# Performance work log

Hardware: AMD Instinct MI355X
Metric: run time of the kernel (lower is better)

The kernel has to match this reference:

```python
import jax
import jax.numpy as jnp
from jax import lax


D_MODEL = 4096
BATCH = 2
SEQ = 8192
DEPTH = 2

HEAD_DIM = 128
MIX_WIDTH = D_MODEL
A_HEADS = MIX_WIDTH // (2 * HEAD_DIM)
B_HEADS = MIX_WIDTH // (2 * HEAD_DIM)
A_WIDTH = A_HEADS * HEAD_DIM
B_WIDTH = B_HEADS * HEAD_DIM
HGRN_CHUNK = 64
SB_Q_BLOCK = 128
NSA_HEADS = MIX_WIDTH // HEAD_DIM
NSA_KV_HEADS = 4
NSA_GROUP = NSA_HEADS // NSA_KV_HEADS
KV_WIDTH = NSA_KV_HEADS * HEAD_DIM
CMP_LEN = 32
CMP_STRIDE = 16
SLC_LEN = 64
SLC_TOP = 16
WINDOW = 512
NSA_Q_BLOCK = 64
N_MEM = 256
XA_HEADS = 4
XA_WIDTH = XA_HEADS * HEAD_DIM
D_FF = ((8 * D_MODEL // 3 + 255) // 256) * 256
CONV_W = 3
ROPE_THETA = 10000.0
DN_ALPHA = (2 * DEPTH) ** 0.25
DN_BETA = (8 * DEPTH) ** -0.25
N_EVEN = (DEPTH + 1) // 2
N_ODD = DEPTH // 2
LN_EPS = 1e-5
RMS_EPS = 1e-6
NEG_INF = -1e30
FORCE_SCORE = 1e9


def layer_norm(x, g, b):
    xf = x.astype(jnp.float32)
    mu = jnp.mean(xf, axis=-1, keepdims=True)
    var = jnp.mean(jnp.square(xf - mu), axis=-1, keepdims=True)
    y = (xf - mu) * lax.rsqrt(var + LN_EPS) * g.astype(jnp.float32) + b.astype(jnp.float32)
    return y.astype(x.dtype)


def rope(t, pos):
    half = t.shape[-1] // 2
    inv_freq = ROPE_THETA ** (-jnp.arange(half, dtype=jnp.float32) / half)
    ang = pos.astype(jnp.float32)[:, None] * inv_freq[None, :]
    cos = jnp.cos(ang)[None, :, None, :]
    sin = jnp.sin(ang)[None, :, None, :]
    tf = t.astype(jnp.float32)
    t1, t2 = tf[..., :half], tf[..., half:]
    return jnp.concatenate([t1 * cos - t2 * sin, t2 * cos + t1 * sin], axis=-1).astype(t.dtype)


def masked_softmax(s, mask):
    s = jnp.where(mask, s, NEG_INF)
    return jnp.where(mask, jax.nn.softmax(s, axis=-1), 0.0)


def hgrn2_chunked(q, f_logit, i, lb):
    B, S, H, Dk = q.shape
    Dv = i.shape[-1]
    C = HGRN_CHUNK
    NC = S // C
    zf = f_logit.astype(jnp.float32)
    log_f = jnp.log(lb + (1.0 - lb) * jax.nn.sigmoid(zf))
    k = (1.0 - lb) * jax.nn.sigmoid(-zf)

    def chunks(t):
        return t.reshape(B, NC, C, H, t.shape[-1]).transpose(1, 0, 3, 2, 4)

    qc = chunks(q.astype(jnp.float32))
    kc = chunks(k)
    vc = chunks(i.astype(jnp.float32))
    bc = jnp.cumsum(chunks(log_f), axis=3)
    causal = jnp.tril(jnp.ones((C, C), dtype=bool))[:, :, None]

    def step(state, inp):
        q_, k_, v_, b_ = inp
        diff = b_[:, :, :, None, :] - b_[:, :, None, :, :]
        decay = jnp.exp(jnp.where(causal, diff, -jnp.inf))
        scores = jnp.einsum('bhtd,bhtsd->bhts', q_, decay * k_[:, :, None, :, :])
        o = jnp.einsum('bhts,bhsv->bhtv', scores, v_)
        o = o + jnp.einsum('bhtd,bhdv->bhtv', q_ * jnp.exp(b_), state)
        b_last = b_[:, :, -1, :]
        k_dec = k_ * jnp.exp(b_last[:, :, None, :] - b_)
        state = state * jnp.exp(b_last)[..., None] + jnp.einsum('bhsd,bhsv->bhdv', k_dec, v_)
        return state, o

    state0 = jnp.zeros((B, H, Dk, Dv), jnp.float32)
    _, o = lax.scan(step, state0, (qc, kc, vc, bc))
    return o.transpose(1, 0, 3, 2, 4).reshape(B, S, H, Dv)


def stick_breaking_attention(q, k, v):
    B, S, H, Dh = q.shape
    nb = S // SB_Q_BLOCK
    scale = Dh ** -0.5
    key_pos = jnp.arange(S)
    qb = q.reshape(B, nb, SB_Q_BLOCK, H, Dh).transpose(1, 0, 3, 2, 4)

    def block(args):
        q_blk, bi = args
        z = jnp.einsum('bhqd,bshd->bhqs', q_blk, k, preferred_element_type=jnp.float32) * scale
        t = bi * SB_Q_BLOCK + jnp.arange(SB_Q_BLOCK)
        mask = key_pos[None, :] < t[:, None]
        log_1m = jnp.where(mask, jax.nn.log_sigmoid(-z), 0.0)
        rev = lax.cumsum(log_1m, axis=3, reverse=True) - log_1m
        w = jnp.where(mask, jnp.exp(jax.nn.log_sigmoid(z) + rev), 0.0)
        return jnp.einsum('bhqs,bshd->bqhd', w.astype(v.dtype), v)

    out = lax.map(block, (qb, jnp.arange(nb)))
    return out.transpose(1, 0, 2, 3, 4).reshape(B, S, H, Dh)


def hgrn_stickbreak_mixer(h, w_in, lb, norm_w, w_out):
    B, S, _ = h.shape
    proj = h @ w_in
    cuts = [A_WIDTH, 2 * A_WIDTH, 3 * A_WIDTH, 4 * A_WIDTH, 4 * A_WIDTH + B_WIDTH, 4 * A_WIDTH + 2 * B_WIDTH]
    a_q, a_f, a_i, a_g, b_q, b_k, b_v = jnp.split(proj, cuts, axis=-1)

    def heads(t, n):
        return t.reshape(B, S, n, HEAD_DIM)

    o_a = hgrn2_chunked(heads(a_q, A_HEADS), heads(a_f, A_HEADS), heads(a_i, A_HEADS),
                        lb.reshape(A_HEADS, HEAD_DIM))
    gate = jax.nn.silu(heads(a_g, A_HEADS).astype(jnp.float32))
    o_a = o_a * lax.rsqrt(jnp.mean(jnp.square(o_a), axis=-1, keepdims=True) + RMS_EPS) \
        * norm_w.astype(jnp.float32) * gate
    o_b = stick_breaking_attention(heads(b_q, B_HEADS), heads(b_k, B_HEADS), heads(b_v, B_HEADS))
    o = jnp.concatenate([o_a.astype(h.dtype).reshape(B, S, A_WIDTH), o_b.reshape(B, S, B_WIDTH)], axis=-1)
    return o @ w_out


def compress_blocks(t, pos_emb, w1, w2, n_cmp):
    idx = jnp.arange(n_cmp)[:, None] * CMP_STRIDE + jnp.arange(CMP_LEN)[None, :]
    blocks = t[:, idx] + pos_emb[None, None, :, None, :]
    hid = jax.nn.gelu(jnp.einsum('bnlgd,lde->bnge', blocks, w1), approximate=False)
    return jnp.einsum('bnge,ef->bngf', hid, w2)


def nsa_mixer(h, w_in, cmp_pos, cmp_w1, cmp_w2, w_out, pos):
    B, S, _ = h.shape
    G, R, Dh = NSA_KV_HEADS, NSA_GROUP, HEAD_DIM
    scale = Dh ** -0.5
    proj = h @ w_in
    q_w = NSA_HEADS * Dh
    cuts = [q_w + j * KV_WIDTH for j in range(7)]
    q, kc, vc, ks, vs, kw, vw, gl = jnp.split(proj, cuts, axis=-1)
    q = q.reshape(B, S, NSA_HEADS, Dh)
    q_nope = q.reshape(B, S, G, R, Dh)
    q_rot = rope(q, pos).reshape(B, S, G, R, Dh)
    kc, vc, ks, vs, kw, vw = [t.reshape(B, S, G, Dh) for t in (kc, vc, ks, vs, kw, vw)]
    ks = rope(ks, pos)
    kw = rope(kw, pos)
    gates = jax.nn.sigmoid(gl.astype(jnp.float32)).reshape(B, S, G, R, 3)

    n_cmp = (S - CMP_LEN) // CMP_STRIDE + 1
    k_cmp = compress_blocks(kc, cmp_pos[0], cmp_w1[0], cmp_w2[0], n_cmp)
    v_cmp = compress_blocks(vc, cmp_pos[1], cmp_w1[1], cmp_w2[1], n_cmp)
    cmp_start = jnp.arange(n_cmp) * CMP_STRIDE
    cmp_end = cmp_start + CMP_LEN - 1
    n_slc = S // SLC_LEN
    n_top = min(SLC_TOP, n_slc)
    slc_start = jnp.arange(n_slc) * SLC_LEN
    overlap = ((cmp_start[:, None] < slc_start[None, :] + SLC_LEN)
               & (cmp_start[:, None] + CMP_LEN > slc_start[None, :])).astype(jnp.float32)
    k_blocks = ks.reshape(B, n_slc, SLC_LEN, G, Dh).transpose(0, 3, 1, 2, 4)
    v_blocks = vs.reshape(B, n_slc, SLC_LEN, G, Dh).transpose(0, 3, 1, 2, 4)
    b_ix = jnp.arange(B)[:, None, None, None]
    g_ix = jnp.arange(G)[None, :, None, None]
    kw_pad = jnp.pad(kw, ((0, 0), (WINDOW, 0), (0, 0), (0, 0)))
    vw_pad = jnp.pad(vw, ((0, 0), (WINDOW, 0), (0, 0), (0, 0)))
    QB = NSA_Q_BLOCK
    nb = S // QB

    def block(bi):
        q0 = bi * QB
        t = q0 + jnp.arange(QB)
        qr = lax.dynamic_slice_in_dim(q_rot, q0, QB, axis=1)
        qn = lax.dynamic_slice_in_dim(q_nope, q0, QB, axis=1)
        gt = lax.dynamic_slice_in_dim(gates, q0, QB, axis=1)
        s_c = jnp.einsum('bqgrd,bngd->bgrqn', qn, k_cmp, preferred_element_type=jnp.float32) * scale
        p_c = masked_softmax(s_c, cmp_end[None, :] <= t[:, None])
        o_c = jnp.einsum('bgrqn,bngd->bqgrd', p_c.astype(v_cmp.dtype), v_cmp)
        imp = jnp.einsum('bgrqn,nj->bgqj', p_c, overlap)
        cur = t // SLC_LEN
        j = jnp.arange(n_slc)
        forced = (j[None, :] == 0) | (j[None, :] == cur[:, None]) | (j[None, :] == cur[:, None] - 1)
        allowed = j[None, :] * SLC_LEN <= t[:, None]
        score = jnp.where(forced, FORCE_SCORE, jnp.where(allowed, imp, -1.0))
        _, idx = lax.top_k(score, n_top)
        k_sel = k_blocks[b_ix, g_ix, idx]
        v_sel = v_blocks[b_ix, g_ix, idx]
        tok = idx[..., None] * SLC_LEN + jnp.arange(SLC_LEN)
        smask = (tok <= t[None, None, :, None, None]).reshape(B, G, 1, QB, n_top * SLC_LEN)
        s_s = jnp.einsum('bqgrd,bgqkld->bgrqkl', qr, k_sel, preferred_element_type=jnp.float32) * scale
        p_s = masked_softmax(s_s.reshape(B, G, R, QB, n_top * SLC_LEN), smask)
        o_s = jnp.einsum('bgrqkl,bgqkld->bqgrd',
                         p_s.reshape(B, G, R, QB, n_top, SLC_LEN).astype(v_sel.dtype), v_sel)
        kwb = lax.dynamic_slice_in_dim(kw_pad, q0, QB + WINDOW, axis=1)
        vwb = lax.dynamic_slice_in_dim(vw_pad, q0, QB + WINDOW, axis=1)
        kp = q0 - WINDOW + jnp.arange(QB + WINDOW)
        wmask = (kp[None, :] >= 0) & (kp[None, :] <= t[:, None]) & (kp[None, :] > t[:, None] - WINDOW)
        s_w = jnp.einsum('bqgrd,bkgd->bgrqk', qr, kwb, preferred_element_type=jnp.float32) * scale
        p_w = masked_softmax(s_w, wmask)
        o_w = jnp.einsum('bgrqk,bkgd->bqgrd', p_w.astype(vwb.dtype), vwb)
        out = gt[..., 0:1] * o_c + gt[..., 1:2] * o_s + gt[..., 2:3] * o_w
        return out.astype(h.dtype)

    o = lax.map(block, jnp.arange(nb))
    o = o.transpose(1, 0, 2, 3, 4, 5).reshape(B, S, NSA_HEADS * Dh)
    return o @ w_out


def memory_cross_attention(h, mem, w_q, w_kv, w_o):
    B, S, _ = h.shape
    q = (h @ w_q).reshape(B, S, XA_HEADS, HEAD_DIM)
    kv = (mem @ w_kv).reshape(mem.shape[0], mem.shape[1], 2, XA_HEADS, HEAD_DIM)
    k, v = kv[:, :, 0], kv[:, :, 1]
    s = jnp.einsum('bshd,bmhd->bhsm', q, k, preferred_element_type=jnp.float32) * HEAD_DIM ** -0.5
    p = jax.nn.softmax(s, axis=-1)
    o = jnp.einsum('bhsm,bmhd->bshd', p.astype(v.dtype), v).reshape(B, S, XA_WIDTH)
    return o @ w_o


def conv_glu_ffn(h, w_up, conv_w, w_down):
    S = h.shape[1]
    a, u = jnp.split(h @ w_up, 2, axis=-1)
    a_pad = jnp.pad(a, ((0, 0), (CONV_W - 1, 0), (0, 0)))
    c = conv_w[CONV_W - 1] * a
    for tap in range(CONV_W - 1):
        c = c + conv_w[tap] * a_pad[:, tap:tap + S]
    return (jax.nn.gelu(c, approximate=False) * u) @ w_down


# ... rest of the reference not shown
```

## Files before the change

### kernel.hip

```cpp
#include <hip/hip_runtime.h>
#include <cstdio>
#include <cstdint>
namespace pg8 {
#define PG8_LAS __attribute__((address_space(3)))
typedef unsigned short bf16_t;
typedef short bf16x8 __attribute__((ext_vector_type(8)));
typedef float f32x4 __attribute__((ext_vector_type(4)));
typedef unsigned u32x4 __attribute__((ext_vector_type(4)));
constexpr int BM = 256, BK = 64, HALF = 128, HTB = HALF * BK * 2  , STAGE_BYTES = 8 * HTB, NXCD = 8, WGM = 8;

__host__ __device__ __forceinline__ int lds_byte(int r, int c) { const int st = (r >> 4) * 2 + (c >> 5), rr = r & 15, cc = c & 31, ob = rr * 64 + cc * 2; return st * 1024 + (ob ^ (((ob >> 9) & 1) << 5)); }
__host__ __device__ __forceinline__ void stage_rc(int b, int& R, int& C) { const int st = b / 1024, sb = b % 1024, swz = sb ^ (((sb >> 9) & 1) << 5); R = (st >> 1) * 16 + swz / 64; C = (st & 1) * 32 + (swz % 64) / 2; }
__host__ __device__ __forceinline__ int perm32(int rho) { const int n = rho >> 4, i = rho & 15; return 8 * (i >> 2) + 4 * n + (i & 3); }

struct Unit { int pm, pn; };
struct Gemm { const bf16_t* A; const bf16_t* Bt; int M, N, K; };

struct StaticOrder {
    int nM, nN, nwg, G, c;
    __host__ __device__ void init(int M, int N, int G_, int c_) { nM = M / BM; nN = N / BM; nwg = nM * nN; G = G_; c = c_; }
    __host__ __device__ bool next(int i, Unit& u) const {
        const long L = (long)i * G + c; if (L >= nwg) return false;
        int wgid = (int)L; { const int q = nwg / NXCD, r = nwg % NXCD, xcd = wgid % NXCD, off = wgid / NXCD; wgid = (xcd < r ? xcd * (q + 1) : r * (q + 1) + (xcd - r) * q) + off; }
        const int nig = WGM * nN, gid = wgid / nig, fm = gid * WGM, gsz = (nM - fm) < WGM ? (nM - fm) : WGM;
// ... 59 lines not shown
};
struct RangeOrder {
    int nM, nN, ntot, c0, nw, c;
    __host__ __device__ void init(int M, int N, int c0_, int nw_, int c_) { nM = M / BM; nN = N / BM; ntot = nM * nN; c0 = c0_; nw = nw_; c = c_; }
    __host__ __device__ bool next(int i, Unit& u) const {
        if (c < c0 || c >= c0 + nw) return false;
        const int L = i * nw + (c - c0); if (L >= ntot) return false;
        u.pm = L / nN; u.pn = L % nN; return true;
    }
    __device__ __forceinline__ void a_ready(const Unit&) const {}
    __device__ __forceinline__ void done(const Unit&) const {}
};

struct ZeroOrder : StaticOrder {
    __host__ __device__ bool next(int i, Unit& u) const { const bool r = StaticOrder::next(i, u); u.pm = 0; u.pn = 0; return r; }
};
template <class Epi, class Sched, bool ALIGN_EPI = false, bool SP2 = false>
__device__ __forceinline__ void gemm_phase(PG8_LAS unsigned char* lds, const Gemm g, const Sched& S, const Epi& E) {
    int tid_l = threadIdx.x; asm volatile("" : "+v"(tid_l)); const int tid = tid_l, wid = __builtin_amdgcn_readfirstlane(tid >> 6), lane = tid & 63, wr = wid >> 2, wc = wid & 3, fr = lane & 15, fq = lane >> 4;
    const int K = g.K, nt = K / BK;
    unsigned voffA[2], voffB[2];
#pragma unroll
    for (int i = 0; i < 2; ++i) { int R, C; stage_rc(tid * 16 + i * 8192, R, C); const int Rb = Epi::PERM ? ((R & ~31) + perm32(R & 31)) : R;
        voffA[i] = (unsigned)(R * K + C) * 2u; voffB[i] = (unsigned)(Rb * K + C) * 2u; }
    const size_t kstep = (size_t)(BK * 2);
    const size_t hstep = (size_t)HALF * K * 2;
    const size_t tstep = 2 * hstep;
    const unsigned ldsw = (unsigned)wid * 1024u;
    const int aoff = lds_byte(wr * 64 + fr, fq * 8), boff = lds_byte(wc * 32 + fr, fq * 8);
#define PG8_SA(b, h) (((b) * 2 + (h)) * HTB)
// ... 132 lines not shown
constexpr size_t WS_W_DOWN = WS_W_UP + 344 * MiB;
constexpr size_t WS_W_C1 = WS_W_DOWN + 172 * MiB;
constexpr size_t WS_W_C2 = WS_W_C1 + 2 * MiB;
constexpr size_t WS_MEMB = WS_W_C2 + 1 * MiB;
constexpr size_t WS_HB = WS_MEMB + 4 * MiB;
constexpr size_t WS_Y = WS_HB + 128 * MiB;
constexpr size_t WS_BIG = WS_Y + 256 * MiB;
constexpr size_t WS_G = WS_BIG + 688 * MiB;
constexpr size_t WS_O = WS_G + 344 * MiB;
constexpr size_t WS_MISC = WS_O + 128 * MiB;
constexpr size_t WS_END = WS_MISC + 64 * MiB;
constexpr size_t WS_XQ = WS_MISC;
constexpr size_t WS_XO = WS_MISC + 16 * MiB;
constexpr size_t WS_XKV = WS_MISC + 32 * MiB;
constexpr size_t WS_LB = WS_MISC + 34 * MiB;
constexpr size_t WS_PROJ0 = WS_BIG;
constexpr size_t WS_SPREV = WS_BIG + 448 * MiB;
constexpr size_t WS_QT = WS_G;
constexpr size_t WS_OINTRA = WS_G + 64 * MiB;
constexpr size_t WS_DEC = WS_G + 192 * MiB;
constexpr size_t WS_DS = WS_Y;
constexpr size_t WS_PROJ1 = WS_BIG;
constexpr size_t WS_QROT = WS_BIG + 232 * MiB;
constexpr size_t WS_KSROT = WS_BIG + 360 * MiB;
constexpr size_t WS_KWROT = WS_BIG + 376 * MiB;
constexpr size_t WS_KCMP = WS_BIG + 392 * MiB;
constexpr size_t WS_VCMP = WS_BIG + 393 * MiB;
constexpr size_t WS_OVL = WS_BIG + 394 * MiB;
constexpr size_t WS_SEL = WS_BIG + 395 * MiB;
constexpr size_t WS_IMP = WS_Y;
constexpr size_t WS_O32 = WS_G;
static_assert(WS_SPREV + 128 * MiB <= WS_G && WS_DEC + 2 * MiB <= WS_O && WS_SEL + MiB <= WS_G, "ws map");
constexpr int CW_TMO = 0, CW_CODE = 1;
constexpr int CW_BAR = 4096;
constexpr int RING_OFF = 0, RING_BYTES = 131072;
constexpr int LDSCTL_OFF = RING_BYTES, MISC_OFF = LDSCTL_OFF + 320;
constexpr int LDS_BYTES = 147456;
static_assert(MISC_OFF + 128 <= LDS_BYTES, "LDS map");

#define GAS __attribute__((address_space(1)))
#define LAS __attribute__((address_space(3)))
typedef unsigned short bf16;
typedef unsigned v4u __attribute__((ext_vector_type(4)));
typedef unsigned v2u __attribute__((ext_vector_type(2)));
typedef float f32x4 __attribute__((ext_vector_type(4)));
// ... 245 lines not shown
        transpose_mat(F, A.in[IN_XA_WKV] + (size_t)l * DM * 2 * XW, DM, 2 * XW, (bf16*)(ws + WS_W_XKV) + (size_t)l * 2 * XW * DM);
        transpose_mat(F, A.in[IN_XA_WO] + (size_t)l * XW * DM, XW, DM, (bf16*)(ws + WS_W_XO) + (size_t)l * DM * XW);
        transpose_mat(F, A.in[IN_FFN_UP] + (size_t)l * DM * DFF2, DM, DFF2, (bf16*)(ws + WS_W_UP) + (size_t)l * DFF2 * DM);
        transpose_mat(F, A.in[IN_FFN_DOWN] + (size_t)l * DFF * DM, DFF, DM, (bf16*)(ws + WS_W_DOWN) + (size_t)l * DM * DFF);
        transpose_mat(F, A.in[IN_NSA_CMP_W1] + (size_t)l * 32 * HD * HD, 32 * HD, HD, (bf16*)(ws + WS_W_C1) + (size_t)l * HD * 32 * HD);
        transpose_mat(F, A.in[IN_NSA_CMP_W2] + (size_t)l * HD * HD, HD, HD, (bf16*)(ws + WS_W_C2) + (size_t)l * HD * HD);
    }
    cvt_flat(F, A.in[IN_X], (bf16*)(ws + WS_HB), (long)MTOK * DM / 8);
    cvt_flat(F, A.in[IN_MEM], (bf16*)(ws + WS_MEMB), (long)BATCH * NMEM * DM / 8);
    { v4u z = {0u, 0u, 0u, 0u}; v4u* p = (v4u*)((bf16*)(ws + WS_W_NSAIN) + (size_t)NSA_IN * DM); const long n = (long)(NSA_INP - NSA_IN) * DM / 8;
      for (long i = (long)F.bid * NTHR + F.tid; i < n; i += (long)F.G * NTHR) p[i] = z; }
    { const float* lbp = A.in[IN_HGRN_LB]; float* lbo = (float*)(ws + WS_LB);
      for (int i = F.bid * NTHR + F.tid; i < A_W; i += F.G * NTHR) { const float a = lbp[i], b = lbp[A_W + i], m = fmaxf(a, b), ea = __expf(a - m), eb = __expf(b - m); lbo[i] = ea / (ea + eb); } }
}

__device__ __forceinline__ void ln_phase(Frame& F, const float* Y, const float* g, const float* b, float* h32, bf16* hb) {
    const int gw = F.bid * NWAVES + F.wave, NGW = F.G * NWAVES;
    for (int m = gw; m < MTOK; m += NGW) {
        const f32x4* yr = (const f32x4*)(Y + (size_t)m * DM) + F.lane;
        f32x4 v[16]; float s = 0.f;
#pragma unroll
        for (int j = 0; j < 16; ++j) { v[j] = yr[64 * j]; s += (v[j].x + v[j].y) + (v[j].z + v[j].w); }
        const float mean = wave_sum(s) * (1.f / DM); float s2 = 0.f;
#pragma unroll
        for (int j = 0; j < 16; ++j) { v[j] = v[j] - mean; s2 += (v[j].x * v[j].x + v[j].y * v[j].y) + (v[j].z * v[j].z + v[j].w * v[j].w); }
        const float rstd = 1.f / sqrtf(wave_sum(s2) * (1.f / DM) + LN_EPS);
        f32x4* o4 = (f32x4*)(h32 + (size_t)m * DM) + F.lane; v2u* o2 = (v2u*)(hb + (size_t)m * DM) + F.lane;
        const f32x4* g4 = (const f32x4*)g + F.lane; const f32x4* b4 = (const f32x4*)b + F.lane;
#pragma unroll
        for (int j = 0; j < 16; ++j) { const f32x4 r = v[j] * rstd * g4[64 * j] + b4[64 * j]; o4[64 * j] = r; v2u w; w.x = pk2(r.x, r.y); w.y = pk2(r.z, r.w); o2[64 * j] = w; }
    }
}

__device__ __forceinline__ void convglu_phase(Frame& F, const bf16* UP, const float* cw, bf16* Gm) {
    constexpr int NCG = DFF / 8, RB = 16, NRB = MTOK / RB;
    const long nitems = (long)NCG * NRB;
    for (long it = (long)F.bid * NTHR + F.tid; it < nitems; it += (long)F.G * NTHR) {
        const int cg = (int)(it % NCG), rb = (int)(it / NCG), c0 = cg * 8, t0 = rb * RB;
        float w0[8], w1[8], w2[8];
#pragma unroll
        for (int j = 0; j < 8; ++j) { w0[j] = cw[c0 + j]; w1[j] = cw[DFF + c0 + j]; w2[j] = cw[2 * DFF + c0 + j]; }
        float am2[8], am1[8];
        if ((t0 & (SEQ - 1)) == 0) {
#pragma unroll
            for (int j = 0; j < 8; ++j) { am2[j] = 0.f; am1[j] = 0.f; }
// ... 316 lines not shown
          const v4u x0 = *(const v4u*)src, x1 = *(const v4u*)(src + 8), x2 = *(const v4u*)(src + 16), x3 = *(const v4u*)(src + 24);
          LAS v4u* dst = (LAS v4u*)(lds + CM_B + f * 272 + ch * 2); dst[0] = x0; dst[1] = x1; dst[2] = x2; dst[3] = x3; }
        LDS_WAIT(); __syncthreads();
        bf16* outp = which ? VCMP : KCMP;
#pragma unroll
        for (int k = 0; k < 4; ++k) { const int tau = wid + 8 * k, ni = tau >> 3, fi = tau & 7;
            const f32x4 a2 = mma_tile<128>(lds + CM_H + ni * 16 * 272, 272, lds + CM_B + fi * 16 * 272, 272, fr, fq);
#pragma unroll
            for (int i = 0; i < 4; ++i) { const int n = nt * 64 + 16 * ni + 4 * fq + i;
                outp[(((size_t)b * NCMPP + n) * NSA_G + g) * HD + 16 * fi + fr] = (n < NCMP) ? (bf16)f2bf(a2[i]) : (bf16)0u; } }
        LDS_WAIT(); __syncthreads();
    }
}
__device__ __forceinline__ unsigned pick4(const unsigned (&a)[4], int i) { return i == 0 ? a[0] : (i == 1 ? a[1] : (i == 2 ? a[2] : a[3])); }
template <int MODE>
__device__ __forceinline__ void nsa_attn_phase(Frame& F, const bf16* P1, const bf16* Qsrc, const bf16* Ksrc, const bf16* Vsrc, const unsigned* SEL, float* O32, float* IMP, bf16* Ob) {
    const int tid = F.tid, wid = F.wave, lane = F.lane, r32 = lane & 31, hi = lane >> 5;
    LAS char* lds = (LAS char*)F.lds;
    LAS float* wsc = (LAS float*)(lds + ATT_WS_OFF + wid * 256);
    const int vb0 = (int)(uintptr_t)(lds + ATT_V_OFF) + v_rd_base(lane);
    KVDma dm; kv_dma_init(dm, MODE <= 1 ? NSA_G * HD : KVW, MODE == 0 ? NSA_G * HD : (MODE == 1 ? NSLC : NSA_INP), wid, lane);
    constexpr int NTB = SEQ / 32, NU = BATCH * NSA_G * NTB;
    for (int rd = 0; ; ++rd) {
        const int idx = (rd & 1) ? rd * F.G + (F.G - 1 - F.bid) : rd * F.G + F.bid;
        if (rd * F.G >= NU) break;
        if (idx >= NU) continue;
        const int tb = NTB - 1 - idx / (BATCH * NSA_G), bg = idx % (BATCH * NSA_G), g = bg % NSA_G, b = bg / NSA_G;
        const size_t rowb = (size_t)b * SEQ; const int t0 = tb * 32;
        const int t = (MODE == 2) ? t0 + 4 * wid + (r32 >> 3) : t0 + r32, head = (MODE == 2) ? g * NSA_R + (r32 & 7) : g * NSA_R + wid;
        const bf16* Kh; const bf16* Vh; long ldk, ldv; int jlo, jhi;
        if (MODE <= 1) { Kh = Ksrc + ((size_t)b * NCMPP * NSA_G + g) * HD; ldk = NSA_G * HD; jlo = 0; jhi = (t0 >> 4) >> 6;
// ... 61 lines not shown
#pragma unroll
                for (int d0 = 0; d0 < 4; ++d0) *(LAS float*)(lds + ((wid * 32 + orow) * 128 + d0 * 32 + r32) * 4) = o[d0][r] * fc[r]; }
            LDS_WAIT(); __syncthreads();
            { const int tok = tid >> 4, j8 = (tid & 15) * 8; f32x4 s0 = {0.f, 0.f, 0.f, 0.f}, s1 = {0.f, 0.f, 0.f, 0.f};
#pragma unroll
              for (int w = 0; w < 8; ++w) { const LAS f32x4* pp = (const LAS f32x4*)(lds + ((w * 32 + tok) * 128 + j8) * 4); s0 += pp[0]; s1 += pp[1]; }
              f32x4* dst = (f32x4*)(IMP + ((rowb + t0 + tok) * NSA_G + g) * NSLC + j8); dst[0] = s0; dst[1] = s1; }
            LDS_WAIT(); __syncthreads();
        } else {
#pragma unroll
            for (int r = 0; r < 16; ++r) { const int orow = crow(r, hi); const float fc = wsc[32 + orow];
                const size_t off = (MODE == 2) ? (rowb + t0 + 4 * wid + (orow >> 3)) * DM + (g * NSA_R + (orow & 7)) * HD + r32 : (rowb + t0 + orow) * DM + head * HD + r32;
#pragma unroll
                for (int d0 = 0; d0 < 4; ++d0) {
                    if (MODE == 0) O32[off + d0 * 32] = o[d0][r] * fc;
                    else if (MODE == 2) O32[off + d0 * 32] += o[d0][r] * fc;
                    else Ob[off + d0 * 32] = (bf16)f2bf(O32[off + d0 * 32] + o[d0][r] * fc); } }
            LDS_WAIT();
        }
    }
}
__device__ __forceinline__ void nsa_topk_phase(Frame& F, const float* IMP, unsigned* SEL) {
    LAS float* sc = (LAS float*)(F.lds + F.wave * 1024);
    const int gw = F.bid * NWAVES + F.wave, NGW = F.G * NWAVES, lane = F.lane;
    for (int it = gw; it < MTOK * NSA_G; it += NGW) {
        const int m = it / NSA_G, t = m & (SEQ - 1), cur = t >> 6;
        const float* ip = IMP + (size_t)it * NSLC;
        const float a0 = ip[lane], a1 = ip[64 + lane];
        sc[lane] = a0; sc[64 + lane] = a1; LDS_WAIT();
        const int j0 = lane, j1 = lane + 64;
        const bool f0 = (j0 == 0) || (j0 == cur) || (j0 == cur - 1), f1 = (j1 == cur) || (j1 == cur - 1);
// ... 20 lines not shown
            for (long i = (long)F.bid * NTHR + F.tid; i < n; i += (long)F.G * NTHR) p[i] = z; } PH_END
#define MIXER0_PHASES \
    PH_BEGIN REP(10) hgrn_phase_a(F, BIG, (const float*)(ws + WS_LB), (bf16*)(ws + WS_QT), (float*)(ws + WS_OINTRA), (float*)(ws + WS_DS), (float*)(ws + WS_DEC)); \
             REP(11) sb_phase(F, BIG, Ob); PH_END \
    PH_BEGIN REP(12) hgrn_phase_b(F, (const float*)(ws + WS_DS), (const float*)(ws + WS_DEC), (bf16*)(ws + WS_SPREV)); PH_END \
    PH_BEGIN REP(13) hgrn_phase_c(F, BIG, (const bf16*)(ws + WS_QT), (const float*)(ws + WS_OINTRA), (const bf16*)(ws + WS_SPREV), args.in[IN_HGRN_NW], Ob); PH_END
#if STAGE <= 2
#define MIXER1_PHASES ZERO_OB_PHASE
#else
#define MIXER1_PHASES \
    PH_BEGIN REP(14) { nsa_rope_phase(F, BIG, (bf16*)(ws + WS_QROT), (bf16*)(ws + WS_KSROT), (bf16*)(ws + WS_KWROT), (bf16*)(ws + WS_OVL)); \
             nsa_compress_phase(F, BIG, args.in[IN_NSA_CMP_POS], (const bf16*)(ws + WS_W_C1), (const bf16*)(ws + WS_W_C2), (bf16*)(ws + WS_KCMP), (bf16*)(ws + WS_VCMP)); } PH_END \
    PH_BEGIN REP(15) { nsa_attn_phase<0>(F, BIG, BIG, (const bf16*)(ws + WS_KCMP), (const bf16*)(ws + WS_VCMP), nullptr, (float*)(ws + WS_O32), nullptr, nullptr); \
             nsa_attn_phase<1>(F, BIG, BIG, (const bf16*)(ws + WS_KCMP), (const bf16*)(ws + WS_OVL), nullptr, nullptr, (float*)(ws + WS_IMP), nullptr); } PH_END \
    PH_BEGIN REP(16) nsa_topk_phase(F, (const float*)(ws + WS_IMP), (unsigned*)(ws + WS_SEL)); PH_END \
    PH_BEGIN nsa_attn_phase<2>(F, BIG, (const bf16*)(ws + WS_QROT), (const bf16*)(ws + WS_KSROT), nullptr, (const unsigned*)(ws + WS_SEL), (float*)(ws + WS_O32), nullptr, nullptr); PH_END \
    PH_BEGIN REP(17) nsa_attn_phase<3>(F, BIG, (const bf16*)(ws + WS_QROT), (const bf16*)(ws + WS_KWROT), nullptr, nullptr, (float*)(ws + WS_O32), nullptr, Ob); PH_END
#endif
#ifndef REPMASK
#define REPMASK 0u
#endif
#define REP(gid) for (int r_ = 0; r_ <= (int)((REPMASK >> (gid)) & 1u); ++r_)
#define PH_BEGIN if (pc >= lo && pc < hi) { F.fresh();
#define PH_END   if (pc + 1 < hi) { XcdBarrier bb_ = bar; asm volatile("" : "+s"(bb_.bar), "+s"(bb_.x)); xcd_barrier(bb_); } } ++pc;
template <int l>
__device__ __forceinline__ void layer_body(Frame& F, const Args& args, const XcdBarrier& bar, int& pc, const int lo, const int hi) {
    unsigned char* ws = args.ws;
    bf16* HB = (bf16*)(ws + WS_HB); float* Y = (float*)(ws + WS_Y); float* H32 = args.out;
    bf16* BIG = (bf16*)(ws + WS_BIG); bf16* Gm = (bf16*)(ws + WS_G); bf16* Ob = (bf16*)(ws + WS_O);
    bf16* XQ = (bf16*)(ws + WS_XQ); bf16* XO = (bf16*)(ws + WS_XO);
        const float* res0 = l == 0 ? args.in[IN_X] : H32;
        PH_BEGIN REP(1) {
            const int N = l == 0 ? AB_IN : NSA_INP;
            pg8::Gemm g{HB, l == 0 ? (const bf16*)(ws + WS_W_ABIN) : (const bf16*)(ws + WS_W_NSAIN), MTOK, N, DM};
            pg8::StaticOrder S; S.init(MTOK, N, F.G, F.bid);
            pg8::EpiBf16<0> E{BIG, N, nullptr, 0, 0, 1.f};
            pg8::gemm_phase<pg8::EpiBf16<0>, pg8::StaticOrder, PG8_ALIGN, PG8_SP2>(F.lds + RING_OFF, g, S, E);
        } PH_END
#if STAGE <= 1
        ZERO_OB_PHASE
#else
        if (l == 0) {
            MIXER0_PHASES
        } else {
            MIXER1_PHASES
        }
#endif
        PH_BEGIN REP(2) {
            pg8::Gemm g{Ob, l == 0 ? (const bf16*)(ws + WS_W_ABOUT) : (const bf16*)(ws + WS_W_NSAOUT), MTOK, DM, DM};
            pg8::StaticOrder S; S.init(MTOK, DM, F.G, F.bid);
            pg8::EpiRes E{Y, res0, DM, DN_ALPHA};
            pg8::gemm_phase<pg8::EpiRes, pg8::StaticOrder, PG8_ALIGN, PG8_SP2>(F.lds + RING_OFF, g, S, E);
        } PH_END
        PH_BEGIN REP(7) ln_phase(F, Y, args.in[IN_LN_G] + (size_t)(l * 3 + 0) * DM, args.in[IN_LN_B] + (size_t)(l * 3 + 0) * DM, H32, HB); PH_END
        PH_BEGIN REP(3) {
            {   pg8::Gemm g{HB, (const bf16*)(ws + WS_W_XQ) + (size_t)l * XW * DM, MTOK, XW, DM};
                pg8::RangeOrder S; S.init(MTOK, XW, 0, 128, F.bid);
                pg8::EpiBf16<0> E{XQ, XW, nullptr, 0, 0, 1.f};
                pg8::gemm_phase<pg8::EpiBf16<0>, pg8::RangeOrder, PG8_ALIGN, PG8_SP2>(F.lds + RING_OFF, g, S, E); }
            {   pg8::Gemm g{(const bf16*)(ws + WS_MEMB), (const bf16*)(ws + WS_W_XKV) + (size_t)l * 2 * XW * DM, BATCH * NMEM, 2 * XW, DM};
                pg8::RangeOrder S; S.init(BATCH * NMEM, 2 * XW, 128, 8, F.bid);
                pg8::EpiBf16<0> E{(bf16*)(ws + WS_XKV) + (size_t)l * BATCH * NMEM * 2 * XW, 2 * XW, nullptr, 0, 0, 1.f};
                pg8::gemm_phase<pg8::EpiBf16<0>, pg8::RangeOrder, PG8_ALIGN, PG8_SP2>(F.lds + RING_OFF, g, S, E); }
        } PH_END
        PH_BEGIN REP(9) xattn_phase(F, XQ, (const bf16*)(ws + WS_XKV) + (size_t)l * BATCH * NMEM * 2 * XW, XO); PH_END
        PH_BEGIN REP(4) {
            pg8::Gemm g{XO, (const bf16*)(ws + WS_W_XO) + (size_t)l * DM * XW, MTOK, DM, XW};
            pg8::StaticOrder S; S.init(MTOK, DM, F.G, F.bid);
            pg8::EpiRes E{Y, H32, DM, DN_ALPHA};
            pg8::gemm_phase<pg8::EpiRes, pg8::StaticOrder, PG8_ALIGN, PG8_SP2>(F.lds + RING_OFF, g, S, E);
        } PH_END
        PH_BEGIN REP(7) ln_phase(F, Y, args.in[IN_LN_G] + (size_t)(l * 3 + 1) * DM, args.in[IN_LN_B] + (size_t)(l * 3 + 1) * DM, H32, HB); PH_END
        PH_BEGIN REP(5) {
            pg8::Gemm g{HB, (const bf16*)(ws + WS_W_UP) + (size_t)l * DFF2 * DM, MTOK, DFF2, DM};
            pg8::StaticOrder S; S.init(MTOK, DFF2, F.G, F.bid);
            pg8::EpiBf16<0> E{BIG, DFF2, nullptr, 0, 0, 1.f};
            pg8::gemm_phase<pg8::EpiBf16<0>, pg8::StaticOrder, PG8_ALIGN, PG8_SP2>(F.lds + RING_OFF, g, S, E);
        } PH_END
#if (REPMASK >> 20) & 1
        PH_BEGIN {
            pg8::Gemm g{HB, (const bf16*)(ws + WS_W_UP) + (size_t)l * DFF2 * DM, MTOK, DFF2, DM};
            pg8::ZeroOrder S; S.init(MTOK, DFF2, F.G, F.bid);
            pg8::EpiBf16<0> E{Gm, DFF2, nullptr, 0, 0, 1.f};
            pg8::gemm_phase<pg8::EpiBf16<0>, pg8::ZeroOrder, PG8_ALIGN, PG8_SP2>(F.lds + RING_OFF, g, S, E);
        } PH_END
#endif
        PH_BEGIN REP(8) convglu_phase(F, BIG, args.in[IN_FFN_CONV] + (size_t)l * 3 * DFF, Gm); PH_END
        PH_BEGIN REP(6) {
            pg8::Gemm g{Gm, (const bf16*)(ws + WS_W_DOWN) + (size_t)l * DM * DFF, MTOK, DM, DFF};
            pg8::StaticOrder S; S.init(MTOK, DM, F.G, F.bid);
            pg8::EpiRes E{Y, H32, DM, DN_ALPHA};
            pg8::gemm_phase<pg8::EpiRes, pg8::StaticOrder, PG8_ALIGN, PG8_SP2>(F.lds + RING_OFF, g, S, E);
        } PH_END
        PH_BEGIN REP(7) ln_phase(F, Y, args.in[IN_LN_G] + (size_t)(l * 3 + 2) * DM, args.in[IN_LN_B] + (size_t)(l * 3 + 2) * DM, H32, HB); PH_END
}
__global__ void __launch_bounds__(NTHR, 2) mega_fwd(Args args) {
    extern __shared__ __attribute__((aligned(16))) unsigned char lds_raw[];
    Frame F;
    F.lds = (LAS unsigned char*)lds_raw; F.ws = args.ws;
    F.tid = threadIdx.x; F.lane = F.tid & 63; F.wave = __builtin_amdgcn_readfirstlane(F.tid >> 6); F.G = gridDim.x;
    unsigned char* ws = args.ws;
    gu32* ctl = (gu32*)(ws + WS_CTL);
    for (int u = F.tid; u < (LDS_BYTES - LDSCTL_OFF) / 4; u += NTHR) ((LAS unsigned*)(F.lds + LDSCTL_OFF))[u] = 0u;
    __syncthreads();
    volatile LAS unsigned* MISC = (volatile LAS unsigned*)(F.lds + MISC_OFF);
    XcdBarrier bar = xcd_barrier_post((unsigned*)(ctl + CW_BAR), MISC + 8);
    const int lo = args.ph_lo, hi = args.ph_hi; int pc = 0;
    bf16* HB = (bf16*)(ws + WS_HB); float* Y = (float*)(ws + WS_Y); float* H32 = args.out;
    bf16* BIG = (bf16*)(ws + WS_BIG); bf16* Gm = (bf16*)(ws + WS_G); bf16* Ob = (bf16*)(ws + WS_O);
    bf16* XQ = (bf16*)(ws + WS_XQ); bf16* XO = (bf16*)(ws + WS_XO);

    PH_BEGIN REP(0) p0_prologue(F, args); PH_END

    layer_body<0>(F, args, bar, pc, lo, hi);
    layer_body<1>(F, args, bar, pc, lo, hi);
}

extern "C" void kernel_launch(void* const* d_in, const int* in_sizes, int n_in, void* d_out, int out_size, void* d_ws, size_t ws_size, hipStream_t stream) {
    static int grid = 0;
    if (grid == 0) {
        if (n_in != 19 || in_sizes[0] != MTOK * DM || out_size != MTOK * DM || ws_size < WS_END) {
            fprintf(stderr, "kernel_launch: shape mismatch n_in %d in0 %d out %d ws %zu (need %zu)\n", n_in, n_in > 0 ? in_sizes[0] : -1, out_size, ws_size, (size_t)WS_END); grid = -1; return; }
        int dev = 0, cus = 0, per_cu = 0;
// ... 17 lines not shown
```

Before: 15.11 ms.

## Store residual stream in bf16 and recompute LayerNorm in GEMM epilogues via stats

The pre-norm residual buffer Y becomes bf16 instead of fp32. LayerNorm phases now write only per-row mean/rstd plus the bf16 normalized activations, skipping the fp32 H32 copy except at the final output. The residual-add GEMM epilogues rebuild the normalized residual from the bf16 Y, the stats and gamma/beta, which removes fp32 read/write traffic on the residual stream. It risks extra precision loss from the bf16 residual, and it also adds a probe flag that suppresses stores on repeated runs of one NSA phase.

```diff
diff --git a/kernel.hip b/kernel.hip
--- a/kernel.hip
+++ b/kernel.hip
@@ -97,6 +97,71 @@
 
 struct ZeroOrder : StaticOrder {
     __host__ __device__ bool next(int i, Unit& u) const { const bool r = StaticOrder::next(i, u); u.pm = 0; u.pn = 0; return r; }
+};
+
+struct EpiResBf {
+    static constexpr bool PERM = true, AFTER_DRAIN = false;
+    bf16_t* Y; const bf16_t* res; int ldc; float alpha;
+    __device__ __forceinline__ void operator()(const f32x4 (&acc)[2][2][4][2], const Unit& u, int wr, int wc, int fr, int fq) const {
+        const int row0 = u.pm * BM + wr * 64 + fr, col0 = u.pn * BM + wc * 32 + 8 * fq;
+#pragma unroll
+        for (int ai = 0; ai < 2; ++ai)
+#pragma unroll
+            for (int m = 0; m < 4; ++m) { const size_t off = (size_t)(row0 + ai * HALF + m * 16) * ldc + col0;
+#pragma unroll
+                for (int bj = 0; bj < 2; ++bj) { const u32x4 r = *(const u32x4*)(res + off + bj * HALF);
+                    const f32x4 v0 = acc[ai][bj][m][0], v1 = acc[ai][bj][m][1];
+                    u32x4 w;
+                    w.x = cvt_pk_bf16(__builtin_bit_cast(float, r.x << 16) * alpha + v0[0], __builtin_bit_cast(float, r.x & 0xffff0000u) * alpha + v0[1]);
+                    w.y = cvt_pk_bf16(__builtin_bit_cast(float, r.y << 16) * alpha + v0[2], __builtin_bit_cast(float, r.y & 0xffff0000u) * alpha + v0[3]);
+                    w.z = cvt_pk_bf16(__builtin_bit_cast(float, r.z << 16) * alpha + v1[0], __builtin_bit_cast(float, r.z & 0xffff0000u) * alpha + v1[1]);
+                    w.w = cvt_pk_bf16(__builtin_bit_cast(float, r.w << 16) * alpha + v1[2], __builtin_bit_cast(float, r.w & 0xffff0000u) * alpha + v1[3]);
+                    *(u32x4*)(Y + off + bj * HALF) = w; } }
+    }
+};
+
+struct EpiResF {
+    static constexpr bool PERM = true, AFTER_DRAIN = false;
+    float* Y; const bf16_t* res; int ldc; float alpha;
+    __device__ __forceinline__ void operator()(const f32x4 (&acc)[2][2][4][2], const Unit& u, int wr, int wc, int fr, int fq) const {
+        const int row0 = u.pm * BM + wr * 64 + fr, col0 = u.pn * BM + wc * 32 + 8 * fq;
+#pragma unroll
+        for (int ai = 0; ai < 2; ++ai)
+#pragma unroll
+            for (int m = 0; m < 4; ++m) { const size_t off = (size_t)(row0 + ai * HALF + m * 16) * ldc + col0;
+#pragma unroll
+                for (int bj = 0; bj < 2; ++bj) { const u32x4 r = *(const u32x4*)(res + off + bj * HALF);
+                    f32x4 o0, o1;
+                    o0[0] = __builtin_bit_cast(float, r.x << 16); o0[1] = __builtin_bit_cast(float, r.x & 0xffff0000u); o0[2] = __builtin_bit_cast(float, r.y << 16); o0[3] = __builtin_bit_cast(float, r.y & 0xffff0000u);
+                    o1[0] = __builtin_bit_cast(float, r.z << 16); o1[1] = __builtin_bit_cast(float, r.z & 0xffff0000u); o1[2] = __builtin_bit_cast(float, r.w << 16); o1[3] = __builtin_bit_cast(float, r.w & 0xffff0000u);
+                    *(f32x4*)(Y + off + bj * HALF) = o0 * alpha + acc[ai][bj][m][0]; *(f32x4*)(Y + off + bj * HALF + 4) = o1 * alpha + acc[ai][bj][m][1]; } }
+    }
+};
+
+struct EpiResLn {
+    static constexpr bool PERM = true, AFTER_DRAIN = false;
+    bf16_t* Y; const float* stats; const float* g; const float* b; int ldc; float alpha;
+    __device__ __forceinline__ void operator()(const f32x4 (&acc)[2][2][4][2], const Unit& u, int wr, int wc, int fr, int fq) const {
+        const int row0 = u.pm * BM + wr * 64 + fr, col0 = u.pn * BM + wc * 32 + 8 * fq;
+        f32x4 gv[2][2], bv[2][2];
+#pragma unroll
+        for (int bj = 0; bj < 2; ++bj)
+#pragma unroll
+            for (int n = 0; n < 2; ++n) { gv[bj][n] = *(const f32x4*)(g + col0 + bj * HALF + 4 * n) * alpha; bv[bj][n] = *(const f32x4*)(b + col0 + bj * HALF + 4 * n) * alpha; }
+#pragma unroll
+        for (int ai = 0; ai < 2; ++ai)
+#pragma unroll
+            for (int m = 0; m < 4; ++m) { const int row = row0 + ai * HALF + m * 16; const size_t off = (size_t)row * ldc + col0;
+                const float mean = stats[2 * row], rstd = stats[2 * row + 1];
+#pragma unroll
+                for (int bj = 0; bj < 2; ++bj) { const u32x4 r = *(const u32x4*)(Y + off + bj * HALF);
+                    f32x4 y0, y1;
+                    y0[0] = __builtin_bit_cast(float, r.x << 16); y0[1] = __builtin_bit_cast(float, r.x & 0xffff0000u); y0[2] = __builtin_bit_cast(float, r.y << 16); y0[3] = __builtin_bit_cast(float, r.y & 0xffff0000u);
+                    y1[0] = __builtin_bit_cast(float, r.z << 16); y1[1] = __builtin_bit_cast(float, r.z & 0xffff0000u); y1[2] = __builtin_bit_cast(float, r.w << 16); y1[3] = __builtin_bit_cast(float, r.w & 0xffff0000u);
+                    const f32x4 o0 = (y0 - mean) * rstd * gv[bj][0] + bv[bj][0] + acc[ai][bj][m][0], o1 = (y1 - mean) * rstd * gv[bj][1] + bv[bj][1] + acc[ai][bj][m][1];
+                    u32x4 w; w.x = cvt_pk_bf16(o0[0], o0[1]); w.y = cvt_pk_bf16(o0[2], o0[3]); w.z = cvt_pk_bf16(o1[0], o1[1]); w.w = cvt_pk_bf16(o1[2], o1[3]);
+                    *(u32x4*)(Y + off + bj * HALF) = w; } }
+    }
 };
 template <class Epi, class Sched, bool ALIGN_EPI = false, bool SP2 = false>
 __device__ __forceinline__ void gemm_phase(PG8_LAS unsigned char* lds, const Gemm g, const Sched& S, const Epi& E) {
@@ -259,6 +324,7 @@
 constexpr size_t WS_XO = WS_MISC + 16 * MiB;
 constexpr size_t WS_XKV = WS_MISC + 32 * MiB;
 constexpr size_t WS_LB = WS_MISC + 34 * MiB;
+constexpr size_t WS_STATS = WS_MISC + 35 * MiB;
 constexpr size_t WS_PROJ0 = WS_BIG;
 constexpr size_t WS_SPREV = WS_BIG + 448 * MiB;
 constexpr size_t WS_QT = WS_G;
@@ -273,7 +339,7 @@
 constexpr size_t WS_VCMP = WS_BIG + 393 * MiB;
 constexpr size_t WS_OVL = WS_BIG + 394 * MiB;
 constexpr size_t WS_SEL = WS_BIG + 395 * MiB;
-constexpr size_t WS_IMP = WS_Y;
+constexpr size_t WS_IMP = WS_G + 256 * MiB;
 constexpr size_t WS_O32 = WS_G;
 static_assert(WS_SPREV + 128 * MiB <= WS_G && WS_DEC + 2 * MiB <= WS_O && WS_SEL + MiB <= WS_G, "ws map");
 constexpr int CW_TMO = 0, CW_CODE = 1;
@@ -549,21 +615,32 @@
       for (int i = F.bid * NTHR + F.tid; i < A_W; i += F.G * NTHR) { const float a = lbp[i], b = lbp[A_W + i], m = fmaxf(a, b), ea = __expf(a - m), eb = __expf(b - m); lbo[i] = ea / (ea + eb); } }
 }
 
-__device__ __forceinline__ void ln_phase(Frame& F, const float* Y, const float* g, const float* b, float* h32, bf16* hb) {
+__device__ __forceinline__ void ln_phase(Frame& F, const bf16* Y, const float* g, const float* b, float* h32, bf16* hb, float* stats) {
     const int gw = F.bid * NWAVES + F.wave, NGW = F.G * NWAVES;
     for (int m = gw; m < MTOK; m += NGW) {
-        const f32x4* yr = (const f32x4*)(Y + (size_t)m * DM) + F.lane;
-        f32x4 v[16]; float s = 0.f;
-#pragma unroll
-        for (int j = 0; j < 16; ++j) { v[j] = yr[64 * j]; s += (v[j].x + v[j].y) + (v[j].z + v[j].w); }
+        const v4u* yr = (const v4u*)(Y + (size_t)m * DM) + F.lane;
+        float v[8][8]; float s = 0.f;
+#pragma unroll
+        for (int j = 0; j < 8; ++j) { const v4u x = yr[64 * j];
+            v[j][0] = bflo(x.x); v[j][1] = bfhi(x.x); v[j][2] = bflo(x.y); v[j][3] = bfhi(x.y); v[j][4] = bflo(x.z); v[j][5] = bfhi(x.z); v[j][6] = bflo(x.w); v[j][7] = bfhi(x.w);
+#pragma unroll
+            for (int q = 0; q < 8; ++q) s += v[j][q]; }
         const float mean = wave_sum(s) * (1.f / DM); float s2 = 0.f;
 #pragma unroll
-        for (int j = 0; j < 16; ++j) { v[j] = v[j] - mean; s2 += (v[j].x * v[j].x + v[j].y * v[j].y) + (v[j].z * v[j].z + v[j].w * v[j].w); }
+        for (int j = 0; j < 8; ++j)
+#pragma unroll
+            for (int q = 0; q < 8; ++q) { v[j][q] -= mean; s2 += v[j][q] * v[j][q]; }
         const float rstd = 1.f / sqrtf(wave_sum(s2) * (1.f / DM) + LN_EPS);
-        f32x4* o4 = (f32x4*)(h32 + (size_t)m * DM) + F.lane; v2u* o2 = (v2u*)(hb + (size_t)m * DM) + F.lane;
-        const f32x4* g4 = (const f32x4*)g + F.lane; const f32x4* b4 = (const f32x4*)b + F.lane;
-#pragma unroll
-        for (int j = 0; j < 16; ++j) { const f32x4 r = v[j] * rstd * g4[64 * j] + b4[64 * j]; o4[64 * j] = r; v2u w; w.x = pk2(r.x, r.y); w.y = pk2(r.z, r.w); o2[64 * j] = w; }
+        if (F.lane == 0) { stats[2 * m] = mean; stats[2 * m + 1] = rstd; }
+#pragma unroll
+        for (int j = 0; j < 8; ++j) { const int c0 = 8 * F.lane + 512 * j;
+            const f32x4 g0 = *(const f32x4*)(g + c0), g1 = *(const f32x4*)(g + c0 + 4), b0 = *(const f32x4*)(b + c0), b1 = *(const f32x4*)(b + c0 + 4);
+            f32x4 r0, r1;
+            r0.x = v[j][0] * rstd * g0.x + b0.x; r0.y = v[j][1] * rstd * g0.y + b0.y; r0.z = v[j][2] * rstd * g0.z + b0.z; r0.w = v[j][3] * rstd * g0.w + b0.w;
+            r1.x = v[j][4] * rstd * g1.x + b1.x; r1.y = v[j][5] * rstd * g1.y + b1.y; r1.z = v[j][6] * rstd * g1.z + b1.z; r1.w = v[j][7] * rstd * g1.w + b1.w;
+            if (h32) { *(f32x4*)(h32 + (size_t)m * DM + c0) = r0; *(f32x4*)(h32 + (size_t)m * DM + c0 + 4) = r1; }
+            v4u w; w.x = pk2(r0.x, r0.y); w.y = pk2(r0.z, r0.w); w.z = pk2(r1.x, r1.y); w.w = pk2(r1.z, r1.w);
+            *(v4u*)(hb + (size_t)m * DM + c0) = w; }
     }
 }
 
@@ -910,7 +987,7 @@
 }
 __device__ __forceinline__ unsigned pick4(const unsigned (&a)[4], int i) { return i == 0 ? a[0] : (i == 1 ? a[1] : (i == 2 ? a[2] : a[3])); }
 template <int MODE>
-__device__ __forceinline__ void nsa_attn_phase(Frame& F, const bf16* P1, const bf16* Qsrc, const bf16* Ksrc, const bf16* Vsrc, const unsigned* SEL, float* O32, float* IMP, bf16* Ob) {
+__device__ __forceinline__ void nsa_attn_phase(Frame& F, const bf16* P1, const bf16* Qsrc, const bf16* Ksrc, const bf16* Vsrc, const unsigned* SEL, float* O32, float* IMP, bf16* Ob, bool probe_nostore = false) {
     const int tid = F.tid, wid = F.wave, lane = F.lane, r32 = lane & 31, hi = lane >> 5;
     LAS char* lds = (LAS char*)F.lds;
     LAS float* wsc = (LAS float*)(lds + ATT_WS_OFF + wid * 256);
@@ -1002,7 +1079,7 @@
 #pragma unroll
                 for (int d0 = 0; d0 < 4; ++d0) {
                     if (MODE == 0) O32[off + d0 * 32] = o[d0][r] * fc;
-                    else if (MODE == 2) O32[off + d0 * 32] += o[d0][r] * fc;
+                    else if (MODE == 2) { if (!probe_nostore) O32[off + d0 * 32] += o[d0][r] * fc; }
                     else Ob[off + d0 * 32] = (bf16)f2bf(O32[off + d0 * 32] + o[d0][r] * fc); } }
             LDS_WAIT();
         }
@@ -1053,7 +1130,7 @@
     PH_BEGIN REP(15) { nsa_attn_phase<0>(F, BIG, BIG, (const bf16*)(ws + WS_KCMP), (const bf16*)(ws + WS_VCMP), nullptr, (float*)(ws + WS_O32), nullptr, nullptr); \
              nsa_attn_phase<1>(F, BIG, BIG, (const bf16*)(ws + WS_KCMP), (const bf16*)(ws + WS_OVL), nullptr, nullptr, (float*)(ws + WS_IMP), nullptr); } PH_END \
     PH_BEGIN REP(16) nsa_topk_phase(F, (const float*)(ws + WS_IMP), (unsigned*)(ws + WS_SEL)); PH_END \
-    PH_BEGIN nsa_attn_phase<2>(F, BIG, (const bf16*)(ws + WS_QROT), (const bf16*)(ws + WS_KSROT), nullptr, (const unsigned*)(ws + WS_SEL), (float*)(ws + WS_O32), nullptr, nullptr); PH_END \
+    PH_BEGIN REP(18) nsa_attn_phase<2>(F, BIG, (const bf16*)(ws + WS_QROT), (const bf16*)(ws + WS_KSROT), nullptr, (const unsigned*)(ws + WS_SEL), (float*)(ws + WS_O32), nullptr, nullptr, r_ > 0); PH_END \
     PH_BEGIN REP(17) nsa_attn_phase<3>(F, BIG, (const bf16*)(ws + WS_QROT), (const bf16*)(ws + WS_KWROT), nullptr, nullptr, (float*)(ws + WS_O32), nullptr, Ob); PH_END
 #endif
 #ifndef REPMASK
@@ -1065,10 +1142,9 @@
 template <int l>
 __device__ __forceinline__ void layer_body(Frame& F, const Args& args, const XcdBarrier& bar, int& pc, const int lo, const int hi) {
     unsigned char* ws = args.ws;
-    bf16* HB = (bf16*)(ws + WS_HB); float* Y = (float*)(ws + WS_Y); float* H32 = args.out;
+    bf16* HB = (bf16*)(ws + WS_HB); bf16* Y = (bf16*)(ws + WS_Y); float* H32 = args.out;
     bf16* BIG = (bf16*)(ws + WS_BIG); bf16* Gm = (bf16*)(ws + WS_G); bf16* Ob = (bf16*)(ws + WS_O);
     bf16* XQ = (bf16*)(ws + WS_XQ); bf16* XO = (bf16*)(ws + WS_XO);
-        const float* res0 = l == 0 ? args.in[IN_X] : H32;
         PH_BEGIN REP(1) {
             const int N = l == 0 ? AB_IN : NSA_INP;
             pg8::Gemm g{HB, l == 0 ? (const bf16*)(ws + WS_W_ABIN) : (const bf16*)(ws + WS_W_NSAIN), MTOK, N, DM};
@@ -1088,10 +1164,12 @@
         PH_BEGIN REP(2) {
             pg8::Gemm g{Ob, l == 0 ? (const bf16*)(ws + WS_W_ABOUT) : (const bf16*)(ws + WS_W_NSAOUT), MTOK, DM, DM};
             pg8::StaticOrder S; S.init(MTOK, DM, F.G, F.bid);
-            pg8::EpiRes E{Y, res0, DM, DN_ALPHA};
-            pg8::gemm_phase<pg8::EpiRes, pg8::StaticOrder, PG8_ALIGN, PG8_SP2>(F.lds + RING_OFF, g, S, E);
+            if (l == 0) { pg8::EpiResBf E{Y, HB, DM, DN_ALPHA};
+                pg8::gemm_phase<pg8::EpiResBf, pg8::StaticOrder, PG8_ALIGN, PG8_SP2>(F.lds + RING_OFF, g, S, E); }
+            else { pg8::EpiResLn E{Y, (const float*)(ws + WS_STATS), args.in[IN_LN_G] + (size_t)2 * DM, args.in[IN_LN_B] + (size_t)2 * DM, DM, DN_ALPHA};
+                pg8::gemm_phase<pg8::EpiResLn, pg8::StaticOrder, PG8_ALIGN, PG8_SP2>(F.lds + RING_OFF, g, S, E); }
         } PH_END
-        PH_BEGIN REP(7) ln_phase(F, Y, args.in[IN_LN_G] + (size_t)(l * 3 + 0) * DM, args.in[IN_LN_B] + (size_t)(l * 3 + 0) * DM, H32, HB); PH_END
+        PH_BEGIN REP(7) ln_phase(F, Y, args.in[IN_LN_G] + (size_t)(l * 3 + 0) * DM, args.in[IN_LN_B] + (size_t)(l * 3 + 0) * DM, nullptr, HB, (float*)(ws + WS_STATS)); PH_END
         PH_BEGIN REP(3) {
             {   pg8::Gemm g{HB, (const bf16*)(ws + WS_W_XQ) + (size_t)l * XW * DM, MTOK, XW, DM};
                 pg8::RangeOrder S; S.init(MTOK, XW, 0, 128, F.bid);
@@ -1106,10 +1184,10 @@
         PH_BEGIN REP(4) {
             pg8::Gemm g{XO, (const bf16*)(ws + WS_W_XO) + (size_t)l * DM * XW, MTOK, DM, XW};
             pg8::StaticOrder S; S.init(MTOK, DM, F.G, F.bid);
-            pg8::EpiRes E{Y, H32, DM, DN_ALPHA};
-            pg8::gemm_phase<pg8::EpiRes, pg8::StaticOrder, PG8_ALIGN, PG8_SP2>(F.lds + RING_OFF, g, S, E);
+            pg8::EpiResLn E{Y, (const float*)(ws + WS_STATS), args.in[IN_LN_G] + (size_t)(l * 3 + 0) * DM, args.in[IN_LN_B] + (size_t)(l * 3 + 0) * DM, DM, DN_ALPHA};
+            pg8::gemm_phase<pg8::EpiResLn, pg8::StaticOrder, PG8_ALIGN, PG8_SP2>(F.lds + RING_OFF, g, S, E);
         } PH_END
-        PH_BEGIN REP(7) ln_phase(F, Y, args.in[IN_LN_G] + (size_t)(l * 3 + 1) * DM, args.in[IN_LN_B] + (size_t)(l * 3 + 1) * DM, H32, HB); PH_END
+        PH_BEGIN REP(7) ln_phase(F, Y, args.in[IN_LN_G] + (size_t)(l * 3 + 1) * DM, args.in[IN_LN_B] + (size_t)(l * 3 + 1) * DM, nullptr, HB, (float*)(ws + WS_STATS)); PH_END
         PH_BEGIN REP(5) {
             pg8::Gemm g{HB, (const bf16*)(ws + WS_W_UP) + (size_t)l * DFF2 * DM, MTOK, DFF2, DM};
             pg8::StaticOrder S; S.init(MTOK, DFF2, F.G, F.bid);
@@ -1128,10 +1206,10 @@
         PH_BEGIN REP(6) {
             pg8::Gemm g{Gm, (const bf16*)(ws + WS_W_DOWN) + (size_t)l * DM * DFF, MTOK, DM, DFF};
             pg8::StaticOrder S; S.init(MTOK, DM, F.G, F.bid);
-            pg8::EpiRes E{Y, H32, DM, DN_ALPHA};
-            pg8::gemm_phase<pg8::EpiRes, pg8::StaticOrder, PG8_ALIGN, PG8_SP2>(F.lds + RING_OFF, g, S, E);
+            pg8::EpiResLn E{Y, (const float*)(ws + WS_STATS), args.in[IN_LN_G] + (size_t)(l * 3 + 1) * DM, args.in[IN_LN_B] + (size_t)(l * 3 + 1) * DM, DM, DN_ALPHA};
+            pg8::gemm_phase<pg8::EpiResLn, pg8::StaticOrder, PG8_ALIGN, PG8_SP2>(F.lds + RING_OFF, g, S, E);
         } PH_END
-        PH_BEGIN REP(7) ln_phase(F, Y, args.in[IN_LN_G] + (size_t)(l * 3 + 2) * DM, args.in[IN_LN_B] + (size_t)(l * 3 + 2) * DM, H32, HB); PH_END
+        PH_BEGIN REP(7) ln_phase(F, Y, args.in[IN_LN_G] + (size_t)(l * 3 + 2) * DM, args.in[IN_LN_B] + (size_t)(l * 3 + 2) * DM, l == 1 ? H32 : nullptr, HB, (float*)(ws + WS_STATS)); PH_END
 }
 __global__ void __launch_bounds__(NTHR, 2) mega_fwd(Args args) {
     extern __shared__ __attribute__((aligned(16))) unsigned char lds_raw[];
@@ -1145,7 +1223,7 @@
     volatile LAS unsigned* MISC = (volatile LAS unsigned*)(F.lds + MISC_OFF);
     XcdBarrier bar = xcd_barrier_post((unsigned*)(ctl + CW_BAR), MISC + 8);
     const int lo = args.ph_lo, hi = args.ph_hi; int pc = 0;
-    bf16* HB = (bf16*)(ws + WS_HB); float* Y = (float*)(ws + WS_Y); float* H32 = args.out;
+    bf16* HB = (bf16*)(ws + WS_HB); bf16* Y = (bf16*)(ws + WS_Y); float* H32 = args.out;
     bf16* BIG = (bf16*)(ws + WS_BIG); bf16* Gm = (bf16*)(ws + WS_G); bf16* Ob = (bf16*)(ws + WS_O);
     bf16* XQ = (bf16*)(ws + WS_XQ); bf16* XO = (bf16*)(ws + WS_XO);
 
```

New measurement: 14.51 ms. -4.0%, faster.
